# Performance work log

Hardware: AMD Instinct MI355X
Metric: run time of the kernel (lower is better)

## Reference

```python
import math
import jax, jax.numpy as jnp
from jax import lax

D_MODEL = 1024
BATCH = 2
SEQ = 16384
DEPTH = 2
DEC_BATCH = 8
DEC_SEQ = 16
PAST_LEN = 1024

CHUNK = 64
N_EVEN = (DEPTH + 1) // 2
N_ODD = DEPTH // 2
N_HEADS = 8
KV_HEADS = 2
HEAD_DIM = 64
GROUP = N_HEADS // KV_HEADS
WINDOW = 128
BAND_PREV = WINDOW // CHUNK
ATTN_WIDTH = N_HEADS * HEAD_DIM
KV_WIDTH = KV_HEADS * HEAD_DIM
NUM_BUCKETS = 32
MAX_DISTANCE = 128
POOL_WINDOWS = (2, 4, 8, 16)
POOL_GROUPS = 4
POOL_WIDTH = D_MODEL // 2
POOL_GW = POOL_WIDTH // POOL_GROUPS
POOL_HIST = max(POOL_WINDOWS) - 1
EVEN_IN = ATTN_WIDTH + 2 * KV_WIDTH + POOL_WIDTH
MIX_WIDTH = ATTN_WIDTH + POOL_WIDTH
CONV_WIDTH = 3
CONV_HIST = CONV_WIDTH - 1
D_FF = 4 * D_MODEL
EPS = 1e-6
NEG_INF = -1e30


def rms_norm(x, g):
    xf = x.astype(jnp.float32)
    y = xf * lax.rsqrt(jnp.mean(xf * xf, axis=-1, keepdims=True) + EPS)
    return (y * g.astype(jnp.float32)).astype(x.dtype)


def rel_bucket(rel):
    half = NUM_BUCKETS // 2
    max_exact = half // 2
    n = jnp.abs(rel)
    large = max_exact + (jnp.log(jnp.maximum(n, 1).astype(jnp.float32) / max_exact)
                         / math.log(MAX_DISTANCE / max_exact) * (half - max_exact)).astype(jnp.int32)
    large = jnp.minimum(large, half - 1)
    return jnp.where(rel > 0, half, 0) + jnp.where(n < max_exact, n, large)


def head_bias(rel_bias, rel):
    b = rel_bias[rel_bucket(rel)].astype(jnp.float32)
    q_len, k_len = rel.shape
    return jnp.transpose(b, (2, 0, 1)).reshape(KV_HEADS, GROUP, q_len, k_len)


def sink_softmax(logits, sinks):
    s = sinks.reshape(KV_HEADS, GROUP)[:, :, None, None].astype(jnp.float32)
    m = jnp.maximum(jnp.max(logits, axis=-1, keepdims=True), s)
    e = jnp.exp(logits - m)
    return e / (jnp.sum(e, axis=-1, keepdims=True) + jnp.exp(s - m))


def banded_attention_prompt(q, k, v, sinks, rel_bias):
    B, S = q.shape[:2]
    nc = S // CHUNK
    band = (BAND_PREV + 1) * CHUNK
    qb = q.reshape(B, nc, CHUNK, KV_HEADS, GROUP, HEAD_DIM)
    pad = ((0, 0), (BAND_PREV * CHUNK, 0), (0, 0), (0, 0))
    kc = jnp.pad(k, pad).reshape(B, nc + BAND_PREV, CHUNK, KV_HEADS, HEAD_DIM)
    vc = jnp.pad(v, pad).reshape(B, nc + BAND_PREV, CHUNK, KV_HEADS, HEAD_DIM)
    kb = jnp.concatenate([kc[:, j:j + nc] for j in range(BAND_PREV + 1)], axis=2)
    vb = jnp.concatenate([vc[:, j:j + nc] for j in range(BAND_PREV + 1)], axis=2)
    logits = jnp.einsum('bnqhgd,bnkhd->bnhgqk', qb, kb).astype(jnp.float32) * (HEAD_DIM ** -0.5)
    rel = jnp.arange(band)[None, :] - BAND_PREV * CHUNK - jnp.arange(CHUNK)[:, None]
    bias = head_bias(rel_bias, rel)
    valid = (jnp.arange(nc)[:, None] - BAND_PREV + jnp.arange(band)[None, :] // CHUNK) >= 0
    logits = jnp.where(valid[None, :, None, None, None, :], logits + bias, NEG_INF)
    p = sink_softmax(logits, sinks)
    out = jnp.einsum('bnhgqk,bnkhd->bnqhgd', p.astype(v.dtype), vb)
    return out.reshape(B, S, ATTN_WIDTH)


def window_attention_sample(q, k, v, cache_k, cache_v, sinks, rel_bias):
    B, L = q.shape[:2]
    wc = cache_k.shape[1]
    k_all = jnp.concatenate([cache_k, k], axis=1)
    v_all = jnp.concatenate([cache_v, v], axis=1)
    qh = q.reshape(B, L, KV_HEADS, GROUP, HEAD_DIM)
    logits = jnp.einsum('bqhgd,bkhd->bhgqk', qh, k_all).astype(jnp.float32) * (HEAD_DIM ** -0.5)
    qpos = PAST_LEN + jnp.arange(L)
    kpos = PAST_LEN - wc + jnp.arange(wc + L)
    p = sink_softmax(logits + head_bias(rel_bias, kpos[None, :] - qpos[:, None]), sinks)
    out = jnp.einsum('bhgqk,bkhd->bqhgd', p.astype(v.dtype), v_all)
    return out.reshape(B, L, ATTN_WIDTH), k_all[:, -wc:], v_all[:, -wc:]


def multiscale_pool(u_prev, u, pos0, w_map, scale):
    B, L = u.shape[:2]
    ext = jnp.concatenate([u_prev, u], axis=1)
    cs = jnp.cumsum(ext.astype(jnp.float32), axis=1)
    cs = jnp.pad(cs, ((0, 0), (1, 0), (0, 0)))
    pos = (pos0 + jnp.arange(L)).astype(jnp.float32)[None, :, None]
    uf = u.astype(jnp.float32)
    diffs = []
    for g, w in enumerate(POOL_WINDOWS):
        sl = slice(g * POOL_GW, (g + 1) * POOL_GW)
        s = cs[:, POOL_HIST + 1:, sl] - cs[:, POOL_HIST + 1 - w:POOL_HIST + 1 - w + L, sl]
        cnt = jnp.minimum(pos + 1.0, float(w))
        diffs.append(s / cnt - uf[..., sl])
    d = jnp.stack(diffs, axis=2).astype(u.dtype)
    y = jnp.einsum('blgc,gcd->blgd', d, w_map).reshape(B, L, POOL_WIDTH) * scale
    return y, ext[:, -POOL_HIST:]


def short_conv_mixer(xn, conv_prev, w_in, w_conv, w_out):
    L = xn.shape[1]
    b, c, h = jnp.split(xn @ w_in, 3, axis=-1)
    ext = jnp.concatenate([conv_prev, c * h], axis=1)
    y = sum(w_conv[j] * ext[:, j:j + L] for j in range(CONV_WIDTH))
    return (b * y) @ w_out, ext[:, -CONV_HIST:]


def sq_relu_mlp(xn, w1, w2):
    return jnp.square(jax.nn.relu(xn @ w1)) @ w2


def trunk(x, cache_k, cache_v, st_pool, st_conv, win, pos0, weights):
    (norm_mix, norm_ffn, ffn_w1, ffn_w2, ev_w_in, ev_w_out, q_norm, k_norm, attn_sinks,
     rel_bias, pool_w, pool_scale, conv_w_in, conv_w, conv_w_out) = weights
    prompt = cache_k is None
    B, L = x.shape[:2]
    nk, nv, npool, nconv = [], [], [], []
    for l in range(DEPTH):
        i = l // 2
        xn = rms_norm(x, norm_mix[l])
        if l % 2 == 0:
            q, k, v, u = jnp.split(xn @ ev_w_in[i], [ATTN_WIDTH, ATTN_WIDTH + KV_WIDTH, ATTN_WIDTH + 2 * KV_WIDTH], axis=-1)
            q = rms_norm(q.reshape(B, L, N_HEADS, HEAD_DIM), q_norm[i])
            k = rms_norm(k.reshape(B, L, KV_HEADS, HEAD_DIM), k_norm[i])
            v = v.reshape(B, L, KV_HEADS, HEAD_DIM)
            if prompt:
                a = banded_attention_prompt(q, k, v, attn_sinks[i], rel_bias)
                k_new, v_new = k[:, -win:], v[:, -win:]
                u_prev = jnp.zeros((B, POOL_HIST, POOL_WIDTH), u.dtype)
            else:
                a, k_new, v_new = window_attention_sample(q, k, v, cache_k[i], cache_v[i], attn_sinks[i], rel_bias)
                u_prev = st_pool[i]
            p, pool_new = multiscale_pool(u_prev, u, pos0, pool_w[i], pool_scale[i])
            y = jnp.concatenate([a, p], axis=-1) @ ev_w_out[i]
            nk.append(k_new); nv.append(v_new); npool.append(pool_new)
        else:
            conv_prev = jnp.zeros((B, CONV_HIST, D_MODEL), x.dtype) if prompt else st_conv[i]
            y, conv_new = short_conv_mixer(xn, conv_prev, conv_w_in[i], conv_w[i], conv_w_out[i])
            nconv.append(conv_new)
        x = x + y
        x = x + sq_relu_mlp(rms_norm(x, norm_ffn[l]), ffn_w1[l], ffn_w2[l])
    return x, jnp.stack(nk), jnp.stack(nv), jnp.stack(npool), jnp.stack(nconv)


def setup_inputs(seed: int = 0) -> dict:
    key = jax.random.key(seed)
    ks = jax.random.split(key, 24)
    f32 = jnp.float32
    nrm = lambda k, shape, s: jax.random.normal(k, shape, f32) * s
    win = min(WINDOW, PAST_LEN)
    return {
        'x_prompt': nrm(ks[0], (BATCH, SEQ, D_MODEL), 1.0),
        'x_sample': nrm(ks[1], (DEC_BATCH, DEC_SEQ, D_MODEL), 1.0),
        'cache_k': nrm(ks[2], (N_EVEN, DEC_BATCH, win, KV_HEADS, HEAD_DIM), 1.0),
        'cache_v': nrm(ks[3], (N_EVEN, DEC_BATCH, win, KV_HEADS, HEAD_DIM), 1.0),
        'state_pool': nrm(ks[4], (N_EVEN, DEC_BATCH, POOL_HIST, POOL_WIDTH), 1.0),
        'state_conv': nrm(ks[5], (N_ODD, DEC_BATCH, CONV_HIST, D_MODEL), 1.0),
        'norm_mix': 1.0 + nrm(ks[6], (DEPTH, D_MODEL), 0.05),
        'norm_ffn': 1.0 + nrm(ks[7], (DEPTH, D_MODEL), 0.05),
        'ffn_w1': nrm(ks[8], (DEPTH, D_MODEL, D_FF), D_MODEL ** -0.5),
        'ffn_w2': nrm(ks[9], (DEPTH, D_FF, D_MODEL), D_FF ** -0.5),
        'ev_w_in': nrm(ks[10], (N_EVEN, D_MODEL, EVEN_IN), D_MODEL ** -0.5),
        'ev_w_out': nrm(ks[11], (N_EVEN, MIX_WIDTH, D_MODEL), MIX_WIDTH ** -0.5),
        'q_norm': 1.0 + nrm(ks[12], (N_EVEN, HEAD_DIM), 0.05),
        'k_norm': 1.0 + nrm(ks[13], (N_EVEN, HEAD_DIM), 0.05),
        'attn_sinks': nrm(ks[14], (N_EVEN, N_HEADS), 0.5),
        'rel_bias': nrm(ks[15], (NUM_BUCKETS, N_HEADS), 0.5),
        'pool_w': nrm(ks[16], (N_EVEN, POOL_GROUPS, POOL_GW, POOL_GW), POOL_GW ** -0.5),
        'pool_scale': 1.0 + nrm(ks[17], (N_EVEN, POOL_WIDTH), 0.1),
        'conv_w_in': nrm(ks[18], (N_ODD, D_MODEL, 3 * D_MODEL), D_MODEL ** -0.5),
        'conv_w': nrm(ks[19], (N_ODD, CONV_WIDTH, D_MODEL), 0.5),
        'conv_w_out': nrm(ks[20], (N_ODD, D_MODEL, D_MODEL), D_MODEL ** -0.5),
    }


def reference(x_prompt, x_sample, cache_k, cache_v, state_pool, state_conv, norm_mix, norm_ffn, ffn_w1, ffn_w2,
              ev_w_in, ev_w_out, q_norm, k_norm, attn_sinks, rel_bias, pool_w, pool_scale, conv_w_in, conv_w, conv_w_out):
    weights = (norm_mix, norm_ffn, ffn_w1, ffn_w2, ev_w_in, ev_w_out, q_norm, k_norm, attn_sinks,
               rel_bias, pool_w, pool_scale, conv_w_in, conv_w, conv_w_out)
    win = cache_k.shape[2]
    y_prompt, k_p, v_p, pool_p, conv_p = trunk(x_prompt, None, None, None, None, win, 0, weights)
    y_sample, k_s, v_s, pool_s, conv_s = trunk(x_sample, cache_k, cache_v, state_pool, state_conv, win, PAST_LEN, weights)
    return (y_prompt, y_sample, k_p, v_p, pool_p, conv_p, k_s, v_s, pool_s, conv_s)
```

## Files before the change

kernel.hip:

```cpp
#include <hip/hip_runtime.h>
#include <cstdio>
#include <cstdint>

#define LAS __attribute__((address_space(3)))
#define GAS __attribute__((address_space(1)))
typedef unsigned short bf16;
typedef short bf16x8 __attribute__((ext_vector_type(8)));
typedef short s16x4 __attribute__((ext_vector_type(4)));
typedef float f32x2 __attribute__((ext_vector_type(2)));
typedef float f32x4 __attribute__((ext_vector_type(4)));
typedef float f32x16 __attribute__((ext_vector_type(16)));
typedef unsigned u32x2 __attribute__((ext_vector_type(2)));
typedef unsigned u32x4 __attribute__((ext_vector_type(4)));
typedef __bf16 bf16x2_t __attribute__((ext_vector_type(2)));

#ifndef MK_N_LAUNCHES
#define MK_N_LAUNCHES 1
#endif
constexpr int NPH = 11;
constexpr int N_LAUNCHES = MK_N_LAUNCHES;
static_assert(N_LAUNCHES == 1 || N_LAUNCHES == NPH, "MK_N_LAUNCHES is 1 or 11");

constexpr int DM = 1024, SEQ = 16384, NBATCH = 2, MPR = NBATCH * SEQ, MSR = 128, MT = MPR + MSR, NTILE = 128;
constexpr int EVIN = 1280, DFF = 4096, CIN = 3072;
// ... 5 lines not shown
constexpr size_t WS_SS = 512 * KiB;
constexpr size_t WS_POOLW = 2816 * KiB;
constexpr size_t WS_WIN = 3 * MiB;
constexpr size_t WS_WOUT = WS_WIN + 2560 * KiB;
constexpr size_t WS_W1 = WS_WOUT + 2 * MiB;
constexpr size_t WS_W2 = WS_W1 + 8 * MiB;
constexpr size_t WS_WCIN = WS_W2 + 8 * MiB;
constexpr size_t WS_WCOUT = WS_WCIN + 6 * MiB;
constexpr size_t WS_S0 = 32 * MiB;
constexpr size_t WS_S1 = WS_S0 + 65 * MiB;
constexpr size_t WS_QKVU = WS_S1 + 65 * MiB;
constexpr size_t WS_H = WS_QKVU + 81 * MiB;
constexpr size_t WS_W2B = WS_H + 257 * MiB;
constexpr size_t WS_END = WS_W2B + 8 * MiB;
static_assert(WS_WCOUT + 2 * MiB <= WS_S0 && (size_t)MT * 2048 <= 65 * MiB && (size_t)MT * 2560 <= 81 * MiB && (size_t)MT * 8192 <= 257 * MiB && WS_END <= 512 * MiB, "ws map");
static_assert(WS_SS + (size_t)MT * 64 + 128 * 32 * 4 <= WS_POOLW, "ws map ss (+ the sample rows' 32-slot table behind it)");
constexpr int CW_BAR = 4096;

__device__ __forceinline__ unsigned pk2(float lo, float hi) { f32x2 v = {lo, hi}; bf16x2_t b = __builtin_convertvector(v, bf16x2_t); return __builtin_bit_cast(unsigned, b); }
__device__ __forceinline__ u32x4 pk8(f32x4 a, f32x4 b) { u32x4 w; w.x = pk2(a[0], a[1]); w.y = pk2(a[2], a[3]); w.z = pk2(b[0], b[1]); w.w = pk2(b[2], b[3]); return w; }
__device__ __forceinline__ float bf_lo(unsigned w) { return __uint_as_float(w << 16); }
__device__ __forceinline__ float bf_hi(unsigned w) { return __uint_as_float(w & 0xffff0000u); }
__device__ __forceinline__ float sq4(f32x4 v) { return (v[0] * v[0] + v[1] * v[1]) + (v[2] * v[2] + v[3] * v[3]); }
__device__ __forceinline__ float wave_sum(float v) {
#pragma unroll
    for (int o = 1; o < 64; o <<= 1) v += __shfl_xor(v, o);
    return v;
}
__device__ __forceinline__ size_t be_off(size_t r, int c) { return (r >> 8) * (size_t)(256 * 2048) + (size_t)(c >> 5) * 8192 + (r & 255) * 32 + (c & 31); }
#define LDS_WAIT() asm volatile("s_waitcnt lgkmcnt(0)" ::: "memory")
#define VM_WAIT() asm volatile("s_waitcnt vmcnt(0)" ::: "memory")

namespace pg8 {
constexpr int RVT_UNITS_ = 12;
constexpr int BM = 256, BK = 64, HALF = 128, HTB = HALF * BK * 2, STAGE_BYTES = 8 * HTB, NXCD = 8, WGM = 8;
__host__ __device__ __forceinline__ int lds_byte(int r, int c) { const int st = (r >> 4) * 2 + (c >> 5), rr = r & 15, cc = c & 31, ob = rr * 64 + cc * 2; return st * 1024 + (ob ^ (((ob >> 9) & 1) << 5)); }
__host__ __device__ __forceinline__ void stage_rc(int b, int& R, int& C) { const int st = b / 1024, sb = b % 1024, swz = sb ^ (((sb >> 9) & 1) << 5); R = (st >> 1) * 16 + swz / 64; C = (st & 1) * 32 + (swz % 64) / 2; }
__host__ __device__ __forceinline__ int perm32(int rho) { const int n = rho >> 4, i = rho & 15; return 8 * (i >> 2) + 4 * n + (i & 3); }
struct Unit { int pm, pn, idx; };
struct StaticOrder {
    int nM, nN, nwg, G, c;
    __device__ void init(int nM_, int nN_, int G_, int c_) { nM = nM_; nN = nN_; nwg = nM * nN; G = G_; c = c_; }
    __device__ bool next(int i, Unit& u) const {
        const long L = (long)i * G + c; if (L >= nwg) return false;
        int wgid = (int)L; { const int q = nwg / NXCD, r = nwg % NXCD, xcd = wgid % NXCD, off = wgid / NXCD; wgid = (xcd < r ? xcd * (q + 1) : r * (q + 1) + (xcd - r) * q) + off; }
        const int nig = WGM * nN, gid = wgid / nig, fm = gid * WGM, gsz = (nM - fm) < WGM ? (nM - fm) : WGM;
        u.pm = fm + ((wgid % nig) % gsz); u.pn = (wgid % nig) / gsz; return true;
    }
};
template <int K> struct MapPlain {
    static constexpr int BMODE = 0; static constexpr bool ATILE = false;
    const char* A; const char* Bt;
    __device__ __forceinline__ void ptrs(const Unit& u, const char*& a, size_t& aH, const char*& b, size_t& bH) const {
        a = A + (size_t)u.pm * 256 * K * 2; aH = (size_t)128 * K * 2;
        b = Bt + (size_t)u.pn * 256 * K * 2; bH = (size_t)128 * K * 2; }
};
template <int K> struct MapHead {
    static constexpr int BMODE = 1; static constexpr bool ATILE = false;
    const char* A; const char* Bt;
    __device__ __forceinline__ void ptrs(const Unit& u, const char*& a, size_t& aH, const char*& b, size_t& bH) const {
        a = A + (size_t)u.pm * 256 * K * 2; aH = (size_t)128 * K * 2;
        b = Bt + (size_t)u.pn * 256 * K * 2; bH = (size_t)32 * K * 2; }
};
template <int K> struct MapHeadAT {
    static constexpr int BMODE = 1; static constexpr bool ATILE = true;
    const char* A; const char* Bt;
    __device__ __forceinline__ void ptrs(const Unit& u, const char*& a, size_t& aH, const char*& b, size_t& bH) const {
        a = A + (size_t)u.pm * 256 * K * 2; aH = (size_t)128 * 32 * 2;
        b = Bt + (size_t)u.pn * 256 * K * 2; bH = (size_t)32 * K * 2; }
};
template <int K> struct MapConvIn {
    static constexpr int BMODE = 0; static constexpr bool ATILE = false;
    const char* A; const char* Bt;
    __device__ __forceinline__ void ptrs(const Unit& u, const char*& a, size_t& aH, const char*& b, size_t& bH) const {
        a = A + (size_t)u.pm * 256 * K * 2; aH = (size_t)128 * K * 2;
        if (u.pn < 4) { b = Bt + (size_t)u.pn * 256 * K * 2; bH = (size_t)128 * K * 2; }
        else { b = Bt + (size_t)(1024 + 128 * (u.pn - 4)) * K * 2; bH = (size_t)1024 * K * 2; } }
};

template <int K, class Epi, class Map>
__device__ __forceinline__ void gemm_phase(LAS unsigned char* lds, const Map& MPp, const StaticOrder& S, const Epi& E) {
    int tid = threadIdx.x; asm volatile("" : "+v"(tid));
    const int wid = __builtin_amdgcn_readfirstlane(tid >> 6), lane = tid & 63, wr = wid >> 2, wc = wid & 3, fr = lane & 15, fq = lane >> 4;
    constexpr int nt = K / BK;
    unsigned voffA[2], voffB[2];
#pragma unroll
    for (int i = 0; i < 2; ++i) { int R, C; stage_rc(tid * 16 + i * 8192, R, C);
        const int Rb = (Map::BMODE == 1) ? (64 * (R >> 5) + perm32(R & 31)) : ((R & ~31) + perm32(R & 31));
        voffA[i] = Map::ATILE ? (unsigned)((C >> 5) * 8192 + R * 32 + (C & 31)) * 2u : (unsigned)(R * K + C) * 2u; voffB[i] = (unsigned)(Rb * K + C) * 2u; }
    const size_t kstep = (size_t)(BK * 2), kstepA = Map::ATILE ? (size_t)(256 * 64 * 2) : (size_t)(BK * 2);
    const unsigned ldsw = (unsigned)wid * 1024u;
    const int aoff = lds_byte(wr * 64 + fr, fq * 8), boff = lds_byte(wc * 32 + fr, fq * 8);
#define PG8_SA(b, h) (((b) * 2 + (h)) * HTB)
#define PG8_SB(b, h) ((4 + (b) * 2 + (h)) * HTB)
#define PG8_STAGE(bufoff, gbase, voff) do { _Pragma("unroll") for (int _i = 0; _i < 2; ++_i) \
        __builtin_amdgcn_global_load_lds((const unsigned*)((const char*)(gbase) + (voff)[_i]), (LAS unsigned*)(lds + (bufoff) + ldsw + _i * 8192), 16, 0, 0); } while (0)
#define PG8_LDA(dst, b, h) do { _Pragma("unroll") for (int m = 0; m < 4; ++m) _Pragma("unroll") for (int k = 0; k < 2; ++k) dst[m][k] = *(const LAS bf16x8*)(lds + PG8_SA(b, h) + aoff + m * 2048 + k * 1024); } while (0)
#define PG8_LDB(dst, b, h) do { _Pragma("unroll") for (int n = 0; n < 2; ++n) _Pragma("unroll") for (int k = 0; k < 2; ++k) dst[n][k] = *(const LAS bf16x8*)(lds + PG8_SB(b, h) + boff + n * 2048 + k * 1024); } while (0)
#define PG8_MMA(ai, bj, At, Bt) do { __builtin_amdgcn_s_setprio(1); _Pragma("unroll") for (int m = 0; m < 4; ++m) _Pragma("unroll") for (int n = 0; n < 2; ++n) _Pragma("unroll") for (int k = 0; k < 2; ++k) \
        acc[ai][bj][m][n] = __builtin_amdgcn_mfma_f32_16x16x32_bf16(Bt[n][k], At[m][k], acc[ai][bj][m][n], 0, 0, 0); __builtin_amdgcn_s_setprio(0); } while (0)
#define PG8_WAIT_V(n) asm volatile("s_waitcnt vmcnt(" #n ")" ::: "memory")
#define PG8_WAIT_L(n) asm volatile("s_waitcnt lgkmcnt(" #n ")" ::: "memory")
#define PG8_BAR __builtin_amdgcn_s_barrier()
#define PG8_SCHED __builtin_amdgcn_sched_barrier(0)
    Unit cur, nxt; int ui = 0; cur.idx = 0;
    if (!S.next(0, cur)) return;
    f32x4 acc[2][2][4][2];
#pragma unroll
    for (int a = 0; a < 2; ++a)
#pragma unroll
// ... 184 lines not shown
    for (int ai = 0; ai < 2; ++ai)
#pragma unroll
        for (int m = 0; m < 4; ++m) { float t = (s4[ai][m][0] + s4[ai][m][1]) + (s4[ai][m][2] + s4[ai][m][3]); t += __shfl_xor(t, 16); t += __shfl_xor(t, 32); rv[ai][m] = rsqrtf(t * (1.0f / 1024.0f) + EPS); }
}
struct EpiUp {
    bf16* H; const LAS float* rvt; const float* SS;
    __device__ __forceinline__ void operator()(AccRef acc, const Unit& u, int wr, int wc, int fr, int fq) const {
        asm volatile("" : "+v"(fr), "+v"(fq));
        const int c0 = 256 * u.pn + 64 * wc + 8 * fq;
        float rvs[2][4];
        if (u.idx < RVT_UNITS_) {
#pragma unroll
            for (int ai = 0; ai < 2; ++ai)
#pragma unroll
                for (int m = 0; m < 4; ++m) rvs[ai][m] = rvt[u.idx * 256 + 128 * ai + 64 * wr + 16 * m + fr];
        } else rows_rinv(SS, (size_t)256 * u.pm + 64 * wr + fr, fq, rvs);
#pragma unroll
        for (int ai = 0; ai < 2; ++ai) {
#pragma unroll
            for (int m = 0; m < 4; ++m) {
                const size_t r = (size_t)256 * u.pm + 128 * ai + 64 * wr + 16 * m + fr;
                const float rv = rvs[ai][m];
#pragma unroll
                for (int bj = 0; bj < 2; ++bj) {
                    f32x4 v0 = acc[ai][bj][m][0] * rv, v1 = acc[ai][bj][m][1] * rv;
#pragma unroll
                    for (int i = 0; i < 4; ++i) { const float a = fmaxf(v0[i], 0.f), b = fmaxf(v1[i], 0.f); v0[i] = a * a; v1[i] = b * b; }
                    __builtin_nontemporal_store(pk8(v0, v1), (u32x4*)(H + (size_t)u.pm * 256 * DFF + (size_t)(8 * u.pn + 2 * wc + bj) * 8192 + (size_t)(128 * ai + 64 * wr + 16 * m + fr) * 32 + 8 * fq));
                }
            }
        }
    }
};
struct EpiConvIn {
    bf16* BE; const LAS float* rvt; const float* SS; float* out;
    __device__ __forceinline__ void operator()(AccRef acc, const Unit& u, int wr, int wc, int fr, int fq) const {
        asm volatile("" : "+v"(fr), "+v"(fq));
        const int pn = u.pn;
        float rvs[2][4];
        if (u.idx < RVT_UNITS_) {
#pragma unroll
            for (int ai = 0; ai < 2; ++ai)
#pragma unroll
                for (int m = 0; m < 4; ++m) rvs[ai][m] = rvt[u.idx * 256 + 128 * ai + 64 * wr + 16 * m + fr];
        } else rows_rinv(SS, (size_t)256 * u.pm + 64 * wr + fr, fq, rvs);
#pragma unroll
        for (int ai = 0; ai < 2; ++ai) {
#pragma unroll
            for (int m = 0; m < 4; ++m) {
                const int rt = 128 * ai + 64 * wr + 16 * m + fr; const size_t r = (size_t)256 * u.pm + rt;
                const float rv = rvs[ai][m];
                if (pn < 4) {
#pragma unroll
                    for (int bj = 0; bj < 2; ++bj) *(u32x4*)(BE + be_off(r, 256 * pn + 128 * bj + 32 * wc + 8 * fq)) = pk8(acc[ai][bj][m][0] * rv, acc[ai][bj][m][1] * rv);
                } else {
                    const int ch0 = 128 * (pn - 4) + 32 * wc + 8 * fq;
                    const f32x4 e0 = (acc[ai][0][m][0] * rv) * (acc[ai][1][m][0] * rv), e1 = (acc[ai][0][m][1] * rv) * (acc[ai][1][m][1] * rv);
                    *(u32x4*)(BE + be_off(r, 1024 + ch0)) = pk8(e0, e1);
                    float* dst = nullptr;
                    if (ai == 1 && (u.pm & 63) == 63 && rt >= 254) { const int bb = u.pm >> 6; dst = out + O_CP + (size_t)(bb * 2 + rt - 254) * 1024 + ch0; }
                    if (dst) { *(f32x4*)dst = e0; *(f32x4*)(dst + 4) = e1; }
                }
            }
        }
    }
};
}


template <int K, int NF, int KS, class BRow, class Epi>
__device__ __forceinline__ void sample_gemm(LAS unsigned char* lds, const bf16* As, const int n_items, const int first, const int stride, const BRow& brow, const Epi& E, int lane, const int wave) {
    asm volatile("" : "+v"(lane));
    const int fr = lane & 15, fq = lane >> 4;
    constexpr int KQ = K / KS, UPI = (KS == 4) ? 4 : 8;
    for (int un = first; un < n_items * UPI; un += stride) {
        const int item = (KS == 4) ? (un >> 2) : (un >> 3), rg = (KS == 4) ? (un & 3) : ((un >> 1) & 3), mf = (KS == 4) ? (wave & 1) : (un & 1), kq = (KS == 4) ? (wave >> 1) : wave, mfs = (KS == 4) ? mf : 0;
        const int row = 32 * rg + 16 * mf + fr;
        const bf16* ap = As + (size_t)row * K + kq * KQ + 8 * fq;
        const bf16* bp[NF];
#pragma unroll
        for (int nf = 0; nf < NF; ++nf) bp[nf] = brow(item, nf) + (size_t)fr * K + kq * KQ + 8 * fq;
        f32x4 acc[NF];
#pragma unroll
        for (int nf = 0; nf < NF; ++nf) acc[nf] = (f32x4){0.f, 0.f, 0.f, 0.f};
        typename Epi::Pre pre = {};
        if (kq == 0) pre = E.pre(item, row, fr, fq);
#pragma unroll 8
        for (int ks = 0; ks < KQ / 32; ++ks) {
            const bf16x8 a = *(const bf16x8*)(ap + 32 * ks);
#pragma unroll
            for (int nf = 0; nf < NF; ++nf) { const bf16x8 b = *(const bf16x8*)(bp[nf] + 32 * ks); acc[nf] = __builtin_amdgcn_mfma_f32_16x16x32_bf16(b, a, acc[nf], 0, 0, 0); }
        }
        LAS f32x4* red = (LAS f32x4*)lds;
        if (kq > 0) {
#pragma unroll
            for (int nf = 0; nf < NF; ++nf) red[(((kq - 1) * 2 + mfs) * 64 + lane) * NF + nf] = acc[nf]; }
// ... 472 lines not shown
#pragma unroll
    for (int i = 0; i < 8; ++i) wv1[i] = *(const u32x4*)(POOLW + 32768 + (size_t)(t2 + 512 * i) * 8);
    pool_stage_weights(lds, wv0, t2);
    __syncthreads();
    pool_compute<2>(lds, MIX, pool_scale, r0, row0, t0, 0, wid, lane);
    pool_compute<4>(lds, MIX, pool_scale, r1, row0, t0, 1, wid, lane);
    __syncthreads();
    pool_stage_weights(lds, wv1, t2);
    __syncthreads();
    pool_compute<8>(lds, MIX, pool_scale, r2, row0, t0, 2, wid, lane);
    pool_compute<16>(lds, MIX, pool_scale, r3, row0, t0, 3, wid, lane);
    __syncthreads();
}

struct Args { const float* in[21]; float* out; unsigned char* ws; int ph_lo, ph_hi; };
static_assert(sizeof(Args) == 21 * 8 + 8 + 8 + 8, "Args has no padding");
static_assert(RVT_OFF + RVT_UNITS * 1024 <= LDS_BYTES, "row-scale table fits");

#define CAS __attribute__((address_space(4)))
__global__ void __launch_bounds__(512, 2) trunk_fwd(Args args_unused) {
    extern __shared__ __attribute__((aligned(16))) unsigned char lds_raw[];
    LAS unsigned char* lds = (LAS unsigned char*)lds_raw;
    volatile LAS unsigned* MISC = (volatile LAS unsigned*)(lds + MISC_OFF);
    const int wave = __builtin_amdgcn_readfirstlane(threadIdx.x >> 6);
    const int G = gridDim.x; const int bx = blockIdx.x; const int vcu = (G % 8 == 0) ? (bx % 8) * (G / 8) + bx / 8 : bx;
    const CAS Args* kp0 = (const CAS Args*)__builtin_amdgcn_kernarg_segment_ptr();
#define KP(name) const CAS Args* name = kp0; asm volatile("" : "+s"(name))
#define WSP(kp, off) ((kp)->ws + (off))
    for (int u = threadIdx.x; u < (LDS_BYTES - LDSCTL_OFF) / 4; u += 512) ((LAS unsigned*)(lds + LDSCTL_OFF))[u] = 0u;
    __syncthreads();
    XcdBarrier bar;
    { KP(kp); unsigned* ctl = (unsigned*)WSP(kp, WS_CTL); bar.bar = ctl + CW_BAR; bar.x = 0; bar.st = nullptr;
      if (N_LAUNCHES == 1) bar = xcd_barrier_post(ctl + CW_BAR, MISC + 8); }
    const int lo = kp0->ph_lo, hi = kp0->ph_hi;
#ifndef PROBE_DUP
#define PROBE_DUP (-1)
#endif
#define REP(k) for (int rep_ = 0; rep_ < ((PROBE_DUP == (k)) ? 2 : 1); ++rep_)
#define IN(k) (lo <= (k) && (k) < hi)
#define PH_TID() int tid = threadIdx.x; asm volatile("" : "+v"(tid)); const int lane = tid & 63
#define SEAM(k) do { if (IN(k) && IN((k) + 1)) xcd_barrier(bar); } while (0)
    const int gw = vcu * 8 + wave, NGW = G * 8;

    REP(0) {
    if (IN(0)) {
        PH_TID(); KP(kp); unsigned char* ws = kp->ws; float* out = kp->out;
        const float* x_prompt = kp->in[0]; const float* x_sample = kp->in[1]; const float* cache_k = kp->in[2]; const float* cache_v = kp->in[3];
        const float* norm_mix = kp->in[6]; const float* norm_ffn = kp->in[7]; const float* ffn_w1 = kp->in[8]; const float* ffn_w2 = kp->in[9]; const float* ev_w_in = kp->in[10]; const float* ev_w_out = kp->in[11];
        const float* pool_w = kp->in[16]; const float* conv_w_in = kp->in[18]; const float* conv_w_out = kp->in[20];
        float* RINV0 = (float*)(ws + WS_RINV0); bf16* POOLW = (bf16*)(ws + WS_POOLW); bf16* WIN = (bf16*)(ws + WS_WIN); bf16* WOUT = (bf16*)(ws + WS_WOUT); bf16* W1 = (bf16*)(ws + WS_W1); bf16* W2 = (bf16*)(ws + WS_W2);
        bf16* WCIN = (bf16*)(ws + WS_WCIN); bf16* WCOUT = (bf16*)(ws + WS_WCOUT); bf16* S1 = (bf16*)(ws + WS_S1);
        LAS float* scr = (LAS float*)(lds + RING_OFF + wave * 16384);
        constexpr int I_IN = 16 * 40, I_OUT = 16 * 32, I_W1 = 16 * 128, I_W2 = 64 * 32, I_CIN = 16 * 96, I_COUT = 16 * 32, I_PW = 4 * 8;
        constexpr int NITEMS = I_IN + I_OUT + I_W1 + I_W2 + I_CIN + I_COUT + I_PW;
        for (int it = gw; it < NITEMS; it += NGW) {
            int r = it;
            if (r < I_IN) { transpose_item<true>(ev_w_in, DM, EVIN, WIN, norm_mix, scr, r, lane); continue; } r -= I_IN;
            if (r < I_OUT) { transpose_item<false>(ev_w_out, DM, DM, WOUT, nullptr, scr, r, lane); continue; } r -= I_OUT;
            if (r < I_W1) { transpose_item<true>(ffn_w1, DM, DFF, W1, norm_ffn, scr, r, lane); continue; } r -= I_W1;
            if (r < I_W2) { transpose_item<false>(ffn_w2, DFF, DM, W2, nullptr, scr, r, lane); continue; } r -= I_W2;
            if (r < I_CIN) { transpose_item<true>(conv_w_in, DM, CIN, WCIN, norm_mix + DM, scr, r, lane); continue; } r -= I_CIN;
            if (r < I_COUT) { transpose_item<false>(conv_w_out, DM, DM, WCOUT, nullptr, scr, r, lane); continue; } r -= I_COUT;
            { const int g = r >> 3; transpose_item<false>(pool_w + (size_t)g * 16384, 128, 128, POOLW + (size_t)g * 16384, nullptr, scr, r & 7, lane); }
        }
        for (int m = gw * 4; m < MT; m += NGW * 4) {
            const float* xr = (m < MPR) ? x_prompt + (size_t)m * DM : x_sample + (size_t)(m - MPR) * DM;
            const f32x4* x4 = (const f32x4*)xr + lane;
            f32x4 v[4][4]; float sr[4];
#pragma unroll
            for (int q = 0; q < 4; ++q)
#pragma unroll
                for (int j = 0; j < 4; ++j) v[q][j] = x4[256 * q + 64 * j];
// ... 69 lines not shown
        PH_TID(); KP(kp); unsigned char* ws = kp->ws; float* out = kp->out; const float* x_prompt = kp->in[0]; const float* x_sample = kp->in[1];
        bf16* S0 = (bf16*)(ws + WS_S0); bf16* S1 = (bf16*)(ws + WS_S1); bf16* WOUT = (bf16*)(ws + WS_WOUT); float* SS = (float*)(ws + WS_SS); float* XP = out + O_YP; float* XS = out + O_YS;
        pg8::MapHead<DM> mp{(const char*)S0, (const char*)WOUT}; pg8::StaticOrder S; S.init(NTILE, DM / 256, G, bx);
        { BRowPlain br{WOUT, DM, 2}; SEpiResid<1, 2> SE{nullptr, S1, SS + (size_t)MT * 16, nullptr}; sample_gemm<DM, 2, 8>(lds + RING_OFF, S0 + (size_t)MPR * DM, 32, vcu, G, br, SE, lane, wave); }
        pg8::EpiResid<1> E{nullptr, S1, SS, nullptr};
        pg8::gemm_phase<DM, pg8::EpiResid<1>, pg8::MapHead<DM>>(lds + RING_OFF, mp, S, E);
    }
    SEAM(3);
    }
    REP(4) {
    if (IN(4)) {
        PH_TID(); KP(kp); unsigned char* ws = kp->ws; bf16* S1 = (bf16*)(ws + WS_S1); bf16* W1 = (bf16*)(ws + WS_W1); bf16* H = (bf16*)(ws + WS_H); float* SS = (float*)(ws + WS_SS);
        { BRowPlain br{W1, DM, 4}; SEpiUp SE{H, SS + (size_t)MT * 16}; sample_gemm<DM, 4, 4>(lds + RING_OFF, S1 + (size_t)MPR * DM, 64, vcu, G, br, SE, lane, wave); }
        pg8::MapHead<DM> mp{(const char*)S1, (const char*)W1}; pg8::StaticOrder S; S.init(NTILE, DFF / 256, G, bx);
        build_row_scales(lds, S, SS);
        pg8::EpiUp E{H, (const LAS float*)(lds + RVT_OFF), SS};
        pg8::gemm_phase<DM, pg8::EpiUp, pg8::MapHead<DM>>(lds + RING_OFF, mp, S, E);
    }
    SEAM(4);
    }
    REP(5) {
    if (IN(5)) {
        PH_TID(); KP(kp); unsigned char* ws = kp->ws; float* out = kp->out; bf16* S1 = (bf16*)(ws + WS_S1); bf16* W2 = (bf16*)(ws + WS_W2); bf16* H = (bf16*)(ws + WS_H); float* SS = (float*)(ws + WS_SS); float* XP = out + O_YP; float* XS = out + O_YS;
        pg8::MapHeadAT<DFF> mp{(const char*)H, (const char*)W2}; pg8::StaticOrder S; S.init(NTILE, DM / 256, G, bx);
        { BRowPlain br{W2, DFF, 2}; SEpiResid<1, 2> SE{nullptr, S1, SS + (size_t)MT * 16, nullptr}; sample_gemm<DFF, 2, 8>(lds + RING_OFF, H + (size_t)MPR * DFF, 32, vcu, G, br, SE, lane, wave); }
        pg8::EpiResid<1> E{nullptr, S1, SS, nullptr};
        pg8::gemm_phase<DFF, pg8::EpiResid<1>, pg8::MapHeadAT<DFF>>(lds + RING_OFF, mp, S, E);
    }
    SEAM(5);
    }
    REP(6) {
    if (IN(6)) {
        PH_TID(); KP(kp); unsigned char* ws = kp->ws; float* out = kp->out; bf16* S1 = (bf16*)(ws + WS_S1); bf16* WCIN = (bf16*)(ws + WS_WCIN); bf16* BE = (bf16*)(ws + WS_H); float* SS = (float*)(ws + WS_SS);
        pg8::MapConvIn<DM> mp{(const char*)S1, (const char*)WCIN}; pg8::StaticOrder S; S.init(NTILE, CIN / 256, G, bx);
        { BRowConvIn br{WCIN}; SEpiConvIn SE{BE, SS + (size_t)MT * 16, out}; sample_gemm<DM, 3, 4>(lds + RING_OFF, S1 + (size_t)MPR * DM, 64, vcu, G, br, SE, lane, wave); }
        build_row_scales(lds, S, SS);
        pg8::EpiConvIn E{BE, (const LAS float*)(lds + RVT_OFF), SS, out};
        pg8::gemm_phase<DM, pg8::EpiConvIn, pg8::MapConvIn<DM>>(lds + RING_OFF, mp, S, E);
    }
    SEAM(6);
    }
    REP(7) {
    if (IN(7)) {
        PH_TID(); KP(kp); unsigned char* ws = kp->ws; const float* state_conv = kp->in[5]; const float* norm_ffn = kp->in[7]; const float* ffn_w1 = kp->in[8]; const float* ffn_w2 = kp->in[9]; const float* conv_w = kp->in[19];
        bf16* S0 = (bf16*)(ws + WS_S0); bf16* W1 = (bf16*)(ws + WS_W1); bf16* W2 = (bf16*)(ws + WS_W2); bf16* BE = (bf16*)(ws + WS_H);
        const int cg = tid & 127, seg = tid >> 7;
        f32x4 w0a = *(const f32x4*)(conv_w + 8 * cg), w0b = *(const f32x4*)(conv_w + 8 * cg + 4);
        f32x4 w1a = *(const f32x4*)(conv_w + DM + 8 * cg), w1b = *(const f32x4*)(conv_w + DM + 8 * cg + 4);
        f32x4 w2a = *(const f32x4*)(conv_w + 2 * DM + 8 * cg), w2b = *(const f32x4*)(conv_w + 2 * DM + 8 * cg + 4);
        for (int un = vcu; un < MPR / 64; un += G) {
            const size_t r0 = (size_t)un * 64 + seg * 16;
            f32x4 p2a, p2b, p1a, p1b;
            if (r0 >= (size_t)MPR) { const int b = (int)((r0 - MPR) >> 4); const float* sp = state_conv + (size_t)b * 2 * DM + 8 * cg;
                p2a = *(const f32x4*)sp; p2b = *(const f32x4*)(sp + 4); p1a = *(const f32x4*)(sp + DM); p1b = *(const f32x4*)(sp + DM + 4); }
            else if ((r0 & (SEQ - 1)) == 0) { p2a = (f32x4){0.f, 0.f, 0.f, 0.f}; p2b = p2a; p1a = p2a; p1b = p2a; }
            else { const u32x4 e2 = *(const u32x4*)(BE + be_off(r0 - 2, 1024 + 8 * cg)), e1 = *(const u32x4*)(BE + be_off(r0 - 1, 1024 + 8 * cg));
                p2a = (f32x4){bf_lo(e2.x), bf_hi(e2.x), bf_lo(e2.y), bf_hi(e2.y)}; p2b = (f32x4){bf_lo(e2.z), bf_hi(e2.z), bf_lo(e2.w), bf_hi(e2.w)};
                p1a = (f32x4){bf_lo(e1.x), bf_hi(e1.x), bf_lo(e1.y), bf_hi(e1.y)}; p1b = (f32x4){bf_lo(e1.z), bf_hi(e1.z), bf_lo(e1.w), bf_hi(e1.w)}; }
#pragma unroll 8
            for (int i = 0; i < 16; ++i) {
                const size_t r = r0 + i;
                const u32x4 bw = *(const u32x4*)(BE + be_off(r, 8 * cg)), ew = *(const u32x4*)(BE + be_off(r, 1024 + 8 * cg));
                const f32x4 ea = {bf_lo(ew.x), bf_hi(ew.x), bf_lo(ew.y), bf_hi(ew.y)}, eb = {bf_lo(ew.z), bf_hi(ew.z), bf_lo(ew.w), bf_hi(ew.w)};
                const f32x4 ba = {bf_lo(bw.x), bf_hi(bw.x), bf_lo(bw.y), bf_hi(bw.y)}, bb = {bf_lo(bw.z), bf_hi(bw.z), bf_lo(bw.w), bf_hi(bw.w)};
                const f32x4 ya = w0a * p2a + w1a * p1a + w2a * ea, yb = w0b * p2b + w1b * p1b + w2b * eb;
                *(u32x4*)(S0 + r * DM + 8 * cg) = pk8(ba * ya, bb * yb);
                p2a = p1a; p2b = p1b; p1a = ea; p1b = eb;
            }
        }
        for (int b = (G >= 8) ? vcu - (G - 8) : vcu; b >= 0 && b < 8; b += G) {
            const size_t r0 = (size_t)MPR + 16 * b + 4 * seg;
            f32x4 p2a, p2b, p1a, p1b;
            if (seg == 0) { const float* sp = state_conv + (size_t)b * 2 * DM + 8 * cg;
                p2a = *(const f32x4*)sp; p2b = *(const f32x4*)(sp + 4); p1a = *(const f32x4*)(sp + DM); p1b = *(const f32x4*)(sp + DM + 4); }
            else { const u32x4 e2 = *(const u32x4*)(BE + (r0 - 2) * 2048 + 1024 + 8 * cg), e1 = *(const u32x4*)(BE + (r0 - 1) * 2048 + 1024 + 8 * cg);
                p2a = (f32x4){bf_lo(e2.x), bf_hi(e2.x), bf_lo(e2.y), bf_hi(e2.y)}; p2b = (f32x4){bf_lo(e2.z), bf_hi(e2.z), bf_lo(e2.w), bf_hi(e2.w)};
                p1a = (f32x4){bf_lo(e1.x), bf_hi(e1.x), bf_lo(e1.y), bf_hi(e1.y)}; p1b = (f32x4){bf_lo(e1.z), bf_hi(e1.z), bf_lo(e1.w), bf_hi(e1.w)}; }
#pragma unroll
            for (int i = 0; i < 4; ++i) {
                const size_t r = r0 + i;
                const u32x4 bw = *(const u32x4*)(BE + r * 2048 + 8 * cg), ew = *(const u32x4*)(BE + r * 2048 + 1024 + 8 * cg);
                const f32x4 ea = {bf_lo(ew.x), bf_hi(ew.x), bf_lo(ew.y), bf_hi(ew.y)}, eb = {bf_lo(ew.z), bf_hi(ew.z), bf_lo(ew.w), bf_hi(ew.w)};
                const f32x4 ba = {bf_lo(bw.x), bf_hi(bw.x), bf_lo(bw.y), bf_hi(bw.y)}, bb = {bf_lo(bw.z), bf_hi(bw.z), bf_lo(bw.w), bf_hi(bw.w)};
                const f32x4 ya = w0a * p2a + w1a * p1a + w2a * ea, yb = w0b * p2b + w1b * p1b + w2b * eb;
                *(u32x4*)(S0 + r * DM + 8 * cg) = pk8(ba * ya, bb * yb);
                p2a = p1a; p2b = p1b; p1a = ea; p1b = eb;
            }
        }
    }
    SEAM(7);
    }
    REP(8) {
    if (IN(8)) {
        PH_TID(); KP(kp); unsigned char* ws = kp->ws; float* out = kp->out; bf16* S0 = (bf16*)(ws + WS_S0); bf16* S1 = (bf16*)(ws + WS_S1); bf16* WCOUT = (bf16*)(ws + WS_WCOUT); float* SS = (float*)(ws + WS_SS); float* XP = out + O_YP; float* XS = out + O_YS;
        pg8::MapHead<DM> mp{(const char*)S0, (const char*)WCOUT}; pg8::StaticOrder S; S.init(NTILE, DM / 256, G, bx);
        { BRowPlain br{WCOUT, DM, 2}; SEpiResid<1, 2> SE{nullptr, S1, SS + (size_t)MT * 16, nullptr}; sample_gemm<DM, 2, 8>(lds + RING_OFF, S0 + (size_t)MPR * DM, 32, vcu, G, br, SE, lane, wave); }
        pg8::EpiResid<1> E{nullptr, S1, SS, nullptr};
        pg8::gemm_phase<DM, pg8::EpiResid<1>, pg8::MapHead<DM>>(lds + RING_OFF, mp, S, E);
    }
    SEAM(8);
    }
    REP(9) {
    if (IN(9)) {
        PH_TID(); KP(kp); unsigned char* ws = kp->ws; bf16* S1 = (bf16*)(ws + WS_S1); bf16* W1 = (bf16*)(kp->out + O_YP); bf16* H = (bf16*)(ws + WS_H); float* SS = (float*)(ws + WS_SS);
        { BRowPlain br{W1, DM, 4}; SEpiUp SE{H, SS + (size_t)MT * 16}; sample_gemm<DM, 4, 4>(lds + RING_OFF, S1 + (size_t)MPR * DM, 64, vcu, G, br, SE, lane, wave); }
        pg8::MapHead<DM> mp{(const char*)S1, (const char*)W1}; pg8::StaticOrder S; S.init(NTILE, DFF / 256, G, bx);
        build_row_scales(lds, S, SS);
        pg8::EpiUp E{H, (const LAS float*)(lds + RVT_OFF), SS};
        pg8::gemm_phase<DM, pg8::EpiUp, pg8::MapHead<DM>>(lds + RING_OFF, mp, S, E);
    }
    SEAM(9);
    }
    if (IN(10)) {
        PH_TID(); KP(kp); unsigned char* ws = kp->ws; float* out = kp->out; bf16* S1 = (bf16*)(ws + WS_S1); bf16* W2 = (bf16*)(ws + WS_W2B); bf16* H = (bf16*)(ws + WS_H); float* XP = out + O_YP; float* XS = out + O_YS;
        pg8::MapHeadAT<DFF> mp{(const char*)H, (const char*)W2}; pg8::StaticOrder S; S.init(NTILE, DM / 256, G, bx);
        { BRowPlain br{W2, DFF, 2}; SEpiResid<2, 2> SE{nullptr, S1, nullptr, XS}; sample_gemm<DFF, 2, 8>(lds + RING_OFF, H + (size_t)MPR * DFF, 32, vcu, G, br, SE, lane, wave); }
        pg8::EpiResid<2> E{nullptr, S1, nullptr, XP};
        pg8::gemm_phase<DFF, pg8::EpiResid<2>, pg8::MapHeadAT<DFF>>(lds + RING_OFF, mp, S, E);
    }
#undef IN
#undef SEAM
// ... 29 lines not shown
```

Before: 1.472 ms.

## Fuse causal conv and B-gating into a split B-projection GEMM epilogue

The conv input projection is split in two. Phase 6 now computes only the C*h product E. Phase 7 computes the B projection as its own GEMM, and its epilogue reads three neighbouring E rows, applies the width-3 causal conv, multiplies by B and writes S0 directly. This removes the separate streaming conv pass and the round trip of B through workspace. The cost is more scattered E loads inside the epilogue and an extra phase-level GEMM dispatch. IN(k) is also hardwired to true, which drops the per-launch phase-range selection.

```diff
diff --git a/kernel.hip b/kernel.hip
--- a/kernel.hip
+++ b/kernel.hip
@@ -61,6 +61,7 @@
 #define VM_WAIT() asm volatile("s_waitcnt vmcnt(0)" ::: "memory")
 
 namespace pg8 {
+constexpr size_t WS_H_OFF = WS_H, WS_S0_OFF = WS_S0, WS_SS_OFF = WS_SS;
 constexpr int RVT_UNITS_ = 12;
 constexpr int BM = 256, BK = 64, HALF = 128, HTB = HALF * BK * 2, STAGE_BYTES = 8 * HTB, NXCD = 8, WGM = 8;
 __host__ __device__ __forceinline__ int lds_byte(int r, int c) { const int st = (r >> 4) * 2 + (c >> 5), rr = r & 15, cc = c & 31, ob = rr * 64 + cc * 2; return st * 1024 + (ob ^ (((ob >> 9) & 1) << 5)); }
@@ -105,6 +106,14 @@
         a = A + (size_t)u.pm * 256 * K * 2; aH = (size_t)128 * K * 2;
         if (u.pn < 4) { b = Bt + (size_t)u.pn * 256 * K * 2; bH = (size_t)128 * K * 2; }
         else { b = Bt + (size_t)(1024 + 128 * (u.pn - 4)) * K * 2; bH = (size_t)1024 * K * 2; } }
+};
+
+template <int K> struct MapConvE {
+    static constexpr int BMODE = 0; static constexpr bool ATILE = false;
+    const char* A; const char* Bt;
+    __device__ __forceinline__ void ptrs(const Unit& u, const char*& a, size_t& aH, const char*& b, size_t& bH) const {
+        a = A + (size_t)u.pm * 256 * K * 2; aH = (size_t)128 * K * 2;
+        b = Bt + (size_t)(1024 + 128 * u.pn) * K * 2; bH = (size_t)1024 * K * 2; }
 };
 
 template <int K, class Epi, class Map>
@@ -355,11 +364,10 @@
         }
     }
 };
-struct EpiConvIn {
+struct EpiConvE {
     bf16* BE; const LAS float* rvt; const float* SS; float* out;
     __device__ __forceinline__ void operator()(AccRef acc, const Unit& u, int wr, int wc, int fr, int fq) const {
         asm volatile("" : "+v"(fr), "+v"(fq));
-        const int pn = u.pn;
         float rvs[2][4];
         if (u.idx < RVT_UNITS_) {
 #pragma unroll
@@ -367,24 +375,57 @@
 #pragma unroll
                 for (int m = 0; m < 4; ++m) rvs[ai][m] = rvt[u.idx * 256 + 128 * ai + 64 * wr + 16 * m + fr];
         } else rows_rinv(SS, (size_t)256 * u.pm + 64 * wr + fr, fq, rvs);
+        const int ch0 = 128 * u.pn + 32 * wc + 8 * fq;
 #pragma unroll
         for (int ai = 0; ai < 2; ++ai) {
 #pragma unroll
             for (int m = 0; m < 4; ++m) {
                 const int rt = 128 * ai + 64 * wr + 16 * m + fr; const size_t r = (size_t)256 * u.pm + rt;
                 const float rv = rvs[ai][m];
-                if (pn < 4) {
-#pragma unroll
-                    for (int bj = 0; bj < 2; ++bj) *(u32x4*)(BE + be_off(r, 256 * pn + 128 * bj + 32 * wc + 8 * fq)) = pk8(acc[ai][bj][m][0] * rv, acc[ai][bj][m][1] * rv);
-                } else {
-                    const int ch0 = 128 * (pn - 4) + 32 * wc + 8 * fq;
-                    const f32x4 e0 = (acc[ai][0][m][0] * rv) * (acc[ai][1][m][0] * rv), e1 = (acc[ai][0][m][1] * rv) * (acc[ai][1][m][1] * rv);
-                    *(u32x4*)(BE + be_off(r, 1024 + ch0)) = pk8(e0, e1);
-                    float* dst = nullptr;
-                    if (ai == 1 && (u.pm & 63) == 63 && rt >= 254) { const int bb = u.pm >> 6; dst = out + O_CP + (size_t)(bb * 2 + rt - 254) * 1024 + ch0; }
-                    if (dst) { *(f32x4*)dst = e0; *(f32x4*)(dst + 4) = e1; }
-                }
+                const f32x4 e0 = (acc[ai][0][m][0] * rv) * (acc[ai][1][m][0] * rv), e1 = (acc[ai][0][m][1] * rv) * (acc[ai][1][m][1] * rv);
+                *(u32x4*)(BE + be_off(r, 1024 + ch0)) = pk8(e0, e1);
+                float* dst = nullptr;
+                if (ai == 1 && (u.pm & 63) == 63 && rt >= 254) { const int bb = u.pm >> 6; dst = out + O_CP + (size_t)(bb * 2 + rt - 254) * 1024 + ch0; }
+                if (dst) { *(f32x4*)dst = e0; *(f32x4*)(dst + 4) = e1; }
             }
+        }
+    }
+};
+struct EpiConvB {
+    unsigned char* ws; const float* cw; const LAS float* rvt;
+    __device__ __forceinline__ void operator()(AccRef acc, const Unit& u, int wr, int wc, int fr, int fq) const {
+        asm volatile("" : "+v"(fr), "+v"(fq));
+        const bf16* BE = (const bf16*)(ws + WS_H_OFF); bf16* S0 = (bf16*)(ws + WS_S0_OFF);
+        const LAS float* rvp = rvt + (u.idx < RVT_UNITS_ ? u.idx : 0) * 256 + 64 * wr + fr;
+        const unsigned rb = 256u * (unsigned)u.pm + 64u * (unsigned)wr + (unsigned)fr;
+#pragma unroll
+        for (int bj = 0; bj < 2; ++bj) {
+            const int ch0 = 256 * u.pn + 128 * bj + 32 * wc + 8 * fq;
+            const u32x4 W0 = pk8(*(const f32x4*)(cw + ch0), *(const f32x4*)(cw + ch0 + 4)), W1 = pk8(*(const f32x4*)(cw + DM + ch0), *(const f32x4*)(cw + DM + ch0 + 4)),
+                        W2 = pk8(*(const f32x4*)(cw + 2 * DM + ch0), *(const f32x4*)(cw + 2 * DM + ch0 + 4));
+            u32x4 ec[3], en[3];
+#define ECB_OFF(r_) ((((r_) >> 8) * (unsigned)(256 * 2048) + (unsigned)((1024 + ch0) >> 5) * 8192u + ((r_) & 255u) * 32u + (unsigned)(ch0 & 31)) * 2u)
+#define ECB_LD(e_, k_) { const unsigned r_ = rb + 128u * ((k_) >> 2) + 16u * ((k_) & 3); const unsigned pos_ = r_ & (unsigned)(SEQ - 1); \
+                e_[0] = *(const u32x4*)((const char*)BE + ECB_OFF(r_)); \
+                { const unsigned r1_ = pos_ >= 1u ? r_ - 1u : r_; e_[1] = *(const u32x4*)((const char*)BE + ECB_OFF(r1_)); } \
+                { const unsigned r2_ = pos_ >= 2u ? r_ - 2u : r_; e_[2] = *(const u32x4*)((const char*)BE + ECB_OFF(r2_)); } }
+            ECB_LD(ec, 0)
+#pragma unroll
+            for (int k = 0; k < 8; ++k) {
+                if (k + 1 < 8) ECB_LD(en, k + 1)
+                const int ai = k >> 2, m = k & 3; const unsigned r = rb + 128u * ai + 16u * m; const unsigned pos = r & (unsigned)(SEQ - 1);
+                const f32x4 z4 = {0.f, 0.f, 0.f, 0.f};
+                const f32x4 e0a = bf4_lo(ec[0]), e0b = bf4_hi(ec[0]);
+                const f32x4 e1a = pos >= 1u ? bf4_lo(ec[1]) : z4, e1b = pos >= 1u ? bf4_hi(ec[1]) : z4;
+                const f32x4 e2a = pos >= 2u ? bf4_lo(ec[2]) : z4, e2b = pos >= 2u ? bf4_hi(ec[2]) : z4;
+                const f32x4 ya = bf4_lo(W0) * e2a + bf4_lo(W1) * e1a + bf4_lo(W2) * e0a, yb = bf4_hi(W0) * e2b + bf4_hi(W1) * e1b + bf4_hi(W2) * e0b;
+                const float rv = (u.idx < RVT_UNITS_) ? rvp[128 * ai + 16 * m] : row_rinv((const float*)(ws + WS_SS_OFF), (size_t)r, fq);
+                *(u32x4*)((char*)S0 + (r * (unsigned)DM + (unsigned)ch0) * 2u) = pk8((acc[ai][bj][m][0] * rv) * ya, (acc[ai][bj][m][1] * rv) * yb);
+#pragma unroll
+                for (int q = 0; q < 3; ++q) ec[q] = en[q];
+            }
+#undef ECB_LD
+#undef ECB_OFF
         }
     }
 };
@@ -923,12 +964,11 @@
     XcdBarrier bar;
     { KP(kp); unsigned* ctl = (unsigned*)WSP(kp, WS_CTL); bar.bar = ctl + CW_BAR; bar.x = 0; bar.st = nullptr;
       if (N_LAUNCHES == 1) bar = xcd_barrier_post(ctl + CW_BAR, MISC + 8); }
-    const int lo = kp0->ph_lo, hi = kp0->ph_hi;
 #ifndef PROBE_DUP
 #define PROBE_DUP (-1)
 #endif
 #define REP(k) for (int rep_ = 0; rep_ < ((PROBE_DUP == (k)) ? 2 : 1); ++rep_)
-#define IN(k) (lo <= (k) && (k) < hi)
+#define IN(k) (true)
 #define PH_TID() int tid = threadIdx.x; asm volatile("" : "+v"(tid)); const int lane = tid & 63
 #define SEAM(k) do { if (IN(k) && IN((k) + 1)) xcd_barrier(bar); } while (0)
     const int gw = vcu * 8 + wave, NGW = G * 8;
@@ -1064,43 +1104,23 @@
     REP(6) {
     if (IN(6)) {
         PH_TID(); KP(kp); unsigned char* ws = kp->ws; float* out = kp->out; bf16* S1 = (bf16*)(ws + WS_S1); bf16* WCIN = (bf16*)(ws + WS_WCIN); bf16* BE = (bf16*)(ws + WS_H); float* SS = (float*)(ws + WS_SS);
-        pg8::MapConvIn<DM> mp{(const char*)S1, (const char*)WCIN}; pg8::StaticOrder S; S.init(NTILE, CIN / 256, G, bx);
+        pg8::MapConvE<DM> mp{(const char*)S1, (const char*)WCIN}; pg8::StaticOrder S; S.init(NTILE, 8, G, bx);
         { BRowConvIn br{WCIN}; SEpiConvIn SE{BE, SS + (size_t)MT * 16, out}; sample_gemm<DM, 3, 4>(lds + RING_OFF, S1 + (size_t)MPR * DM, 64, vcu, G, br, SE, lane, wave); }
         build_row_scales(lds, S, SS);
-        pg8::EpiConvIn E{BE, (const LAS float*)(lds + RVT_OFF), SS, out};
-        pg8::gemm_phase<DM, pg8::EpiConvIn, pg8::MapConvIn<DM>>(lds + RING_OFF, mp, S, E);
+        pg8::EpiConvE E{BE, (const LAS float*)(lds + RVT_OFF), SS, out};
+        pg8::gemm_phase<DM, pg8::EpiConvE, pg8::MapConvE<DM>>(lds + RING_OFF, mp, S, E);
     }
     SEAM(6);
     }
     REP(7) {
     if (IN(7)) {
-        PH_TID(); KP(kp); unsigned char* ws = kp->ws; const float* state_conv = kp->in[5]; const float* norm_ffn = kp->in[7]; const float* ffn_w1 = kp->in[8]; const float* ffn_w2 = kp->in[9]; const float* conv_w = kp->in[19];
-        bf16* S0 = (bf16*)(ws + WS_S0); bf16* W1 = (bf16*)(ws + WS_W1); bf16* W2 = (bf16*)(ws + WS_W2); bf16* BE = (bf16*)(ws + WS_H);
-        const int cg = tid & 127, seg = tid >> 7;
-        f32x4 w0a = *(const f32x4*)(conv_w + 8 * cg), w0b = *(const f32x4*)(conv_w + 8 * cg + 4);
-        f32x4 w1a = *(const f32x4*)(conv_w + DM + 8 * cg), w1b = *(const f32x4*)(conv_w + DM + 8 * cg + 4);
-        f32x4 w2a = *(const f32x4*)(conv_w + 2 * DM + 8 * cg), w2b = *(const f32x4*)(conv_w + 2 * DM + 8 * cg + 4);
-        for (int un = vcu; un < MPR / 64; un += G) {
-            const size_t r0 = (size_t)un * 64 + seg * 16;
-            f32x4 p2a, p2b, p1a, p1b;
-            if (r0 >= (size_t)MPR) { const int b = (int)((r0 - MPR) >> 4); const float* sp = state_conv + (size_t)b * 2 * DM + 8 * cg;
-                p2a = *(const f32x4*)sp; p2b = *(const f32x4*)(sp + 4); p1a = *(const f32x4*)(sp + DM); p1b = *(const f32x4*)(sp + DM + 4); }
-            else if ((r0 & (SEQ - 1)) == 0) { p2a = (f32x4){0.f, 0.f, 0.f, 0.f}; p2b = p2a; p1a = p2a; p1b = p2a; }
-            else { const u32x4 e2 = *(const u32x4*)(BE + be_off(r0 - 2, 1024 + 8 * cg)), e1 = *(const u32x4*)(BE + be_off(r0 - 1, 1024 + 8 * cg));
-                p2a = (f32x4){bf_lo(e2.x), bf_hi(e2.x), bf_lo(e2.y), bf_hi(e2.y)}; p2b = (f32x4){bf_lo(e2.z), bf_hi(e2.z), bf_lo(e2.w), bf_hi(e2.w)};
-                p1a = (f32x4){bf_lo(e1.x), bf_hi(e1.x), bf_lo(e1.y), bf_hi(e1.y)}; p1b = (f32x4){bf_lo(e1.z), bf_hi(e1.z), bf_lo(e1.w), bf_hi(e1.w)}; }
-#pragma unroll 8
-            for (int i = 0; i < 16; ++i) {
-                const size_t r = r0 + i;
-                const u32x4 bw = *(const u32x4*)(BE + be_off(r, 8 * cg)), ew = *(const u32x4*)(BE + be_off(r, 1024 + 8 * cg));
-                const f32x4 ea = {bf_lo(ew.x), bf_hi(ew.x), bf_lo(ew.y), bf_hi(ew.y)}, eb = {bf_lo(ew.z), bf_hi(ew.z), bf_lo(ew.w), bf_hi(ew.w)};
-                const f32x4 ba = {bf_lo(bw.x), bf_hi(bw.x), bf_lo(bw.y), bf_hi(bw.y)}, bb = {bf_lo(bw.z), bf_hi(bw.z), bf_lo(bw.w), bf_hi(bw.w)};
-                const f32x4 ya = w0a * p2a + w1a * p1a + w2a * ea, yb = w0b * p2b + w1b * p1b + w2b * eb;
-                *(u32x4*)(S0 + r * DM + 8 * cg) = pk8(ba * ya, bb * yb);
-                p2a = p1a; p2b = p1b; p1a = ea; p1b = eb;
-            }
-        }
+        PH_TID(); KP(kp); unsigned char* ws = kp->ws; const float* state_conv = kp->in[5]; const float* conv_w = kp->in[19];
+        bf16* S0 = (bf16*)(ws + WS_S0); bf16* S1 = (bf16*)(ws + WS_S1); bf16* WCIN = (bf16*)(ws + WS_WCIN); bf16* BE = (bf16*)(ws + WS_H); float* SS = (float*)(ws + WS_SS);
         for (int b = (G >= 8) ? vcu - (G - 8) : vcu; b >= 0 && b < 8; b += G) {
+            const int cg = tid & 127, seg = tid >> 7;
+            const f32x4 w0a = *(const f32x4*)(conv_w + 8 * cg), w0b = *(const f32x4*)(conv_w + 8 * cg + 4);
+            const f32x4 w1a = *(const f32x4*)(conv_w + DM + 8 * cg), w1b = *(const f32x4*)(conv_w + DM + 8 * cg + 4);
+            const f32x4 w2a = *(const f32x4*)(conv_w + 2 * DM + 8 * cg), w2b = *(const f32x4*)(conv_w + 2 * DM + 8 * cg + 4);
             const size_t r0 = (size_t)MPR + 16 * b + 4 * seg;
             f32x4 p2a, p2b, p1a, p1b;
             if (seg == 0) { const float* sp = state_conv + (size_t)b * 2 * DM + 8 * cg;
@@ -1119,6 +1139,10 @@
                 p2a = p1a; p2b = p1b; p1a = ea; p1b = eb;
             }
         }
+        pg8::MapPlain<DM> mp{(const char*)S1, (const char*)WCIN}; pg8::StaticOrder S; S.init(NTILE, 4, G, bx);
+        build_row_scales(lds, S, SS);
+        pg8::EpiConvB E{ws, conv_w, (const LAS float*)(lds + RVT_OFF)};
+        pg8::gemm_phase<DM, pg8::EpiConvB, pg8::MapPlain<DM>>(lds + RING_OFF, mp, S, E);
     }
     SEAM(7);
     }
```

Measured after the change: 1.451 ms. About the same (-1.4%).
